# Kernel tuning notes

Hardware: AMD Instinct MI355X
Metric: run time of the kernel (lower is better)

## Reference

```python
"""Hybrid chunk-causal streaming-encoder layer with Hymba-style parallel head groups.

Per layer i:
  x += 1/2 * SwiGLU(RMSNorm(x))                                  (macaron half-FFN #1)
  h = RMSNorm(x);  [u | q | k | v] = h @ w_in                    (one combined input projection)
  y_ssm = GLU(S5(u))                                             (diagonal complex SSM head group)
  y_sb  = StickBreakingAttention(QKNorm(q), QKNorm(k), v)        (stick-breaking head group)
  x += concat(RMSNorm(y_ssm), RMSNorm(y_sb)) @ w_out             (one output projection)
  x += 1/2 * SwiGLU(RMSNorm(x))                                  (macaron half-FFN #2)
  x += RMSNorm((p[i] @ w_ple_proj) * sigmoid(RMSNorm(x) @ w_ple_gate))   (per-layer embedding)
Inputs: x (BATCH, SEQ, D_MODEL) f32, p (DEPTH, BATCH, SEQ, PLE_DIM) f32, parameters stacked over DEPTH.
Output: (BATCH, SEQ, D_MODEL).
"""
import math
import jax
import jax.numpy as jnp
from jax import lax

D_MODEL = 2048
BATCH = 8
SEQ = 4096
DEPTH = 1

CHUNK = 64
PLE_DIM = 256
MIX_WIDTH = D_MODEL
SSM_WIDTH = MIX_WIDTH // 2
SSM_GROUP = 16
SSM_GROUPS = SSM_WIDTH // SSM_GROUP
SSM_STATE = 64
SB_WIDTH = MIX_WIDTH - SSM_WIDTH
SB_HEAD_DIM = 128
SB_HEADS = SB_WIDTH // SB_HEAD_DIM
Q_BLOCK = 128
D_FF = ((8 * D_MODEL // 3 + 255) // 256) * 256
EPS = 1e-6
DT_MIN = 1e-3
DT_MAX = 1e-1
LAMBDA_RE_MAX = -1e-4


def rms_norm(x, gain):
    xf = x.astype(jnp.float32)
    y = xf * lax.rsqrt(jnp.mean(xf * xf, axis=-1, keepdims=True) + EPS)
    return (y * gain.astype(jnp.float32)).astype(x.dtype)


def swiglu(h, w_gate, w_up, w_down):
    return (jax.nn.silu(h @ w_gate) * (h @ w_up)) @ w_down


def _ssm_combine(left, right):
    a_l, b_l = left
    a_r, b_r = right
    return a_l * a_r, a_r * b_l + b_r


def s5_mixer(u, lam_re, lam_im, b_re, b_im, c_re, c_im, log_dt, d_skip, w_glu, b_glu):
    """u: (B, L, SSM_WIDTH) -> (B, L, SSM_WIDTH). Groups of 16 channels share one 64-dim complex diagonal state."""
    bsz, seq, _ = u.shape
    f32 = jnp.float32
    lam = lax.complex(jnp.minimum(lam_re.astype(f32), LAMBDA_RE_MAX), lam_im.astype(f32))
    dt = jnp.exp(log_dt.astype(f32))[:, None]
    lam_bar = jnp.exp(lam * dt)
    b_bar = ((lam_bar - 1.0) / lam)[:, :, None] * lax.complex(b_re.astype(f32), b_im.astype(f32))
    c = lax.complex(c_re.astype(f32), c_im.astype(f32))
    d = d_skip.astype(f32).reshape(SSM_GROUPS, SSM_GROUP)
    n_chunks = seq // CHUNK
    u_c = u.astype(f32).reshape(bsz, n_chunks, CHUNK, SSM_GROUPS, SSM_GROUP).transpose(1, 0, 2, 3, 4)
    a_chunk = jnp.broadcast_to(lam_bar, (bsz, CHUNK, SSM_GROUPS, SSM_STATE))

    def step(state, u_k):
        bu = jnp.einsum("bcgh,gph->bcgp", u_k, b_bar)
        a_cum, s_in = lax.associative_scan(_ssm_combine, (a_chunk, bu), axis=1)
        s = s_in + a_cum * state[:, None]
        y = jnp.real(jnp.einsum("bcgp,ghp->bcgh", s, c)) + d * u_k
        return s[:, -1], y

    state0 = jnp.zeros((bsz, SSM_GROUPS, SSM_STATE), jnp.complex64)
    _, y = lax.scan(step, state0, u_c)
    y = y.transpose(1, 0, 2, 3, 4).reshape(bsz, seq, SSM_WIDTH)
    z = jax.nn.gelu(y)
    out = z * jax.nn.sigmoid(z @ w_glu.astype(f32) + b_glu.astype(f32))
    return out.astype(u.dtype)


def stick_breaking_attention(q, k, v):
    """q, k, v: (B, H, L, Dh) -> (B, H, L, Dh). Strictly causal stick-breaking weights, no softmax, no positions."""
    f32 = jnp.float32
    seq = q.shape[2]
    scale = SB_HEAD_DIM ** -0.5
    qf, kf, vf = q.astype(f32), k.astype(f32), v.astype(f32)
    outs = []
    for blk in range(seq // Q_BLOCK):
        q0 = blk * Q_BLOCK
        k_end = q0 + Q_BLOCK
        z = jnp.einsum("bhqd,bhkd->bhqk", qf[:, :, q0:k_end], kf[:, :, :k_end]) * scale
        q_pos = q0 + jnp.arange(Q_BLOCK)[:, None]
        k_pos = jnp.arange(k_end)[None, :]
        before = k_pos < q_pos
        log_keep = jnp.where(before, jax.nn.log_sigmoid(-z), 0.0)
        log_pass = lax.cumsum(log_keep, axis=3, reverse=True) - log_keep
        w = jnp.where(before, jnp.exp(jax.nn.log_sigmoid(z) + log_pass), 0.0)
        outs.append(jnp.einsum("bhqk,bhkd->bhqd", w, vf[:, :, :k_end]))
    return jnp.concatenate(outs, axis=2).astype(q.dtype)


def setup_inputs(seed: int = 0) -> dict:
    key = jax.random.key(seed)
    ks = iter(jax.random.split(key, 40))
    D, F = D_MODEL, D_FF
    G, H, P = SSM_GROUPS, SSM_GROUP, SSM_STATE

    def nrm(shape, scale):
        return scale * jax.random.normal(next(ks), shape, jnp.float32)

    def gain(n):
        return 1.0 + nrm((DEPTH, n), 0.02)

    n_idx = jnp.arange(P, dtype=jnp.float32)
    return {
        "x": nrm((BATCH, SEQ, D), 1.0),
        "p": nrm((DEPTH, BATCH, SEQ, PLE_DIM), 1.0),
        "ffn1_norm": gain(D),
        "ffn1_w_gate": nrm((DEPTH, D, F), D ** -0.5),
        "ffn1_w_up": nrm((DEPTH, D, F), D ** -0.5),
        "ffn1_w_down": nrm((DEPTH, F, D), F ** -0.5),
        "mix_norm": gain(D),
        "w_in": nrm((DEPTH, D, SSM_WIDTH + 3 * SB_WIDTH), D ** -0.5),
        "ssm_lambda_re": -0.5 + nrm((DEPTH, G, P), 0.01),
        "ssm_lambda_im": math.pi * jnp.broadcast_to(n_idx, (DEPTH, G, P)) + nrm((DEPTH, G, P), 0.01),
        "ssm_b_re": nrm((DEPTH, G, P, H), (2 * H) ** -0.5),
        "ssm_b_im": nrm((DEPTH, G, P, H), (2 * H) ** -0.5),
        "ssm_c_re": nrm((DEPTH, G, H, P), (2 * P) ** -0.5),
        "ssm_c_im": nrm((DEPTH, G, H, P), (2 * P) ** -0.5),
        "ssm_log_dt": jax.random.uniform(next(ks), (DEPTH, G), jnp.float32, math.log(DT_MIN), math.log(DT_MAX)),
        "ssm_d": nrm((DEPTH, SSM_WIDTH), 1.0),
        "ssm_w_glu": nrm((DEPTH, SSM_WIDTH, SSM_WIDTH), SSM_WIDTH ** -0.5),
        "ssm_b_glu": nrm((DEPTH, SSM_WIDTH), 0.01),
        "q_norm": gain(SB_HEAD_DIM),
        "k_norm": gain(SB_HEAD_DIM),
        "out_norm_ssm": gain(SSM_WIDTH),
        "out_norm_sb": gain(SB_WIDTH),
        "w_out": nrm((DEPTH, MIX_WIDTH, D), MIX_WIDTH ** -0.5),
        "ffn2_norm": gain(D),
        "ffn2_w_gate": nrm((DEPTH, D, F), D ** -0.5),
        "ffn2_w_up": nrm((DEPTH, D, F), D ** -0.5),
        "ffn2_w_down": nrm((DEPTH, F, D), F ** -0.5),
        "ple_norm": gain(D),
        "w_ple_gate": nrm((DEPTH, D, D), D ** -0.5),
        "w_ple_proj": nrm((DEPTH, PLE_DIM, D), PLE_DIM ** -0.5),
        "ple_post_norm": gain(D),
    }


def reference(x, p, ffn1_norm, ffn1_w_gate, ffn1_w_up, ffn1_w_down, mix_norm, w_in,
              ssm_lambda_re, ssm_lambda_im, ssm_b_re, ssm_b_im, ssm_c_re, ssm_c_im,
              ssm_log_dt, ssm_d, ssm_w_glu, ssm_b_glu, q_norm, k_norm,
              out_norm_ssm, out_norm_sb, w_out, ffn2_norm, ffn2_w_gate, ffn2_w_up,
              ffn2_w_down, ple_norm, w_ple_gate, w_ple_proj, ple_post_norm):
    bsz, seq, _ = x.shape
    for i in range(DEPTH):
        x = x + 0.5 * swiglu(rms_norm(x, ffn1_norm[i]), ffn1_w_gate[i], ffn1_w_up[i], ffn1_w_down[i])

        h = rms_norm(x, mix_norm[i])
        proj = h @ w_in[i]
        u = proj[..., :SSM_WIDTH]
        q = proj[..., SSM_WIDTH:SSM_WIDTH + SB_WIDTH].reshape(bsz, seq, SB_HEADS, SB_HEAD_DIM)
        k = proj[..., SSM_WIDTH + SB_WIDTH:SSM_WIDTH + 2 * SB_WIDTH].reshape(bsz, seq, SB_HEADS, SB_HEAD_DIM)
        v = proj[..., SSM_WIDTH + 2 * SB_WIDTH:].reshape(bsz, seq, SB_HEADS, SB_HEAD_DIM)

        y_ssm = s5_mixer(u, ssm_lambda_re[i], ssm_lambda_im[i], ssm_b_re[i], ssm_b_im[i],
                         ssm_c_re[i], ssm_c_im[i], ssm_log_dt[i], ssm_d[i], ssm_w_glu[i], ssm_b_glu[i])

        q = rms_norm(q, q_norm[i]).transpose(0, 2, 1, 3)
        k = rms_norm(k, k_norm[i]).transpose(0, 2, 1, 3)
        y_sb = stick_breaking_attention(q, k, v.transpose(0, 2, 1, 3))
        y_sb = y_sb.transpose(0, 2, 1, 3).reshape(bsz, seq, SB_WIDTH)

        mixed = jnp.concatenate([rms_norm(y_ssm, out_norm_ssm[i]), rms_norm(y_sb, out_norm_sb[i])], axis=-1)
        x = x + mixed @ w_out[i]

        x = x + 0.5 * swiglu(rms_norm(x, ffn2_norm[i]), ffn2_w_gate[i], ffn2_w_up[i], ffn2_w_down[i])

        gate = jax.nn.sigmoid(rms_norm(x, ple_norm[i]) @ w_ple_gate[i])
        e = (p[i] @ w_ple_proj[i]) * gate
        x = x + rms_norm(e, ple_post_norm[i])
    return x
```

## Files before the change

kernel.hip:

```cpp
#include <hip/hip_runtime.h>
#include <hip/hip_cooperative_groups.h>
#include <cstdio>
#include <cstdint>
namespace cg = cooperative_groups;
namespace pg8 {
#define PG8_LAS __attribute__((address_space(3)))
typedef unsigned short bf16_t;
typedef short bf16x8 __attribute__((ext_vector_type(8)));
typedef float f32x4 __attribute__((ext_vector_type(4)));
typedef unsigned u32x4 __attribute__((ext_vector_type(4)));
constexpr int BM = 256, BK = 64, HALF = 128, HTB = HALF * BK * 2  , STAGE_BYTES = 8 * HTB, NXCD = 8, WGM = 8;

__host__ __device__ __forceinline__ int lds_byte(int r, int c) { const int st = (r >> 4) * 2 + (c >> 5), rr = r & 15, cc = c & 31, ob = rr * 64 + cc * 2; return st * 1024 + (ob ^ (((ob >> 9) & 1) << 5)); }
__host__ __device__ __forceinline__ void stage_rc(int b, int& R, int& C) { const int st = b / 1024, sb = b % 1024, swz = sb ^ (((sb >> 9) & 1) << 5); R = (st >> 1) * 16 + swz / 64; C = (st & 1) * 32 + (swz % 64) / 2; }
__host__ __device__ __forceinline__ int perm32(int rho) { const int n = rho >> 4, i = rho & 15; return 8 * (i >> 2) + 4 * n + (i & 3); }

struct Unit { int pm, pn, kh, par; };
struct Gemm { const bf16_t* A; const bf16_t* Bt; int M, N, K, KU; };

struct StaticOrder {
    int nM, nN, nwg, G, c;
    __host__ __device__ void init(int M, int N, int G_, int c_) { nM = M / BM; nN = N / BM; nwg = nM * nN; G = G_; c = c_; }
    __host__ __device__ bool next(int i, Unit& u) const {
        const long L = (long)i * G + c; if (L >= nwg) return false;
// ... 356 lines not shown
#undef PG8_SB
#undef PG8_STAGE
#undef PG8_LDA
#undef PG8_LDB
#undef PG8_MMA
#undef PG8_WAIT_V
#undef PG8_WAIT_L
#undef PG8_BAR
#undef PG8_SCHED
}
}
constexpr int NWAVES = 8, NTHREADS = 512;
constexpr int DM = 2048, NB = 8, SEQ = 4096, MROWS = NB * SEQ, FF = 5632, PLE = 256;
constexpr int SSMW = 1024, NG = 64, GH = 16, NP = 64, SBW = 1024, NHEAD = 8, HD = 128, NIN = 4096;
constexpr size_t MiB = 1u << 20;
constexpr size_t WS_STAT = 0;
constexpr size_t WS_BAR = 960 * 1024;
constexpr int BAR_WORDS = 3456;
constexpr size_t WS_LAM8 = 1 * MiB;
constexpr size_t WS_SSMMAT = 2 * MiB;
constexpr size_t WS_WGU1 = 8 * MiB, WS_WD1 = 52 * MiB, WS_WIN = 74 * MiB, WS_WGLU = 90 * MiB, WS_WOUT = 92 * MiB, WS_WGU2 = 100 * MiB, WS_WD2 = 144 * MiB, WS_WPG = 166 * MiB, WS_WPP = 174 * MiB;
constexpr size_t WS_PB = 176 * MiB;
constexpr size_t WS_XB = 192 * MiB;
constexpr size_t WS_YMIX = 320 * MiB;
constexpr size_t WS_ACT = 448 * MiB;
constexpr size_t WS_UG = WS_ACT, WS_Q = WS_ACT + 64 * MiB, WS_K = WS_ACT + 128 * MiB, WS_V = WS_ACT + 192 * MiB, WS_Z = WS_ACT + 256 * MiB, WS_E = WS_ACT;
constexpr size_t WS_XB8 = 832 * MiB;
constexpr size_t WS_END = 896 * MiB;
enum { ST_SS1 = 0, ST_SS2, ST_SSM, ST_SB, ST_SS3, ST_SS4, ST_SSE, ST_N };
constexpr int RING_BYTES = 131072, XCH_OFF = RING_BYTES, LDS_BYTES = 147456;

#define GAS __attribute__((address_space(1)))
#define LAS __attribute__((address_space(3)))
typedef unsigned short bf16;
typedef unsigned v4u __attribute__((ext_vector_type(4)));
typedef unsigned v2u __attribute__((ext_vector_type(2)));
typedef float f32x4 __attribute__((ext_vector_type(4)));
typedef short bf16x8 __attribute__((ext_vector_type(8)));
#define LDS_WAIT() asm volatile("s_waitcnt lgkmcnt(0)" ::: "memory")
using pg8::cvt_pk_bf16;
__device__ __forceinline__ float wave_sum(float v) {
#pragma unroll
    for (int o = 1; o < 64; o <<= 1) v += __shfl_xor(v, o);
    return v;
}
__device__ __forceinline__ f32x4 mfma16(bf16x8 a, bf16x8 b, f32x4 c) { return __builtin_amdgcn_mfma_f32_16x16x32_bf16(a, b, c, 0, 0, 0); }

#ifndef MK_DUP
#define MK_DUP 0u
#endif
constexpr int P0_REP = 1 + (int)(MK_DUP & 1u), P4_REP = 1 + (int)((MK_DUP >> 4) & 1u);
__device__ __forceinline__ void tr_item(const float* W, int K, int N, const float* gain, bf16* WT, int k0, int n0, int dstrow, LAS float* scr, int lane, float f8s) {
    const int c4 = lane & 15, r0 = lane >> 4;
#pragma unroll 4
    for (int i = 0; i < 16; ++i) { const int kk = 4 * i + r0; f32x4 v = *(const GAS f32x4*)(W + (size_t)(k0 + kk) * N + n0 + 4 * c4); if (gain) v = v * gain[k0 + kk];
        *(LAS f32x4*)(scr + kk * 64 + 4 * (c4 ^ (2 * ((kk >> 3) & 7)))) = v; }
    LDS_WAIT(); asm volatile("" ::: "memory");
    const int c = lane & 7;
#pragma unroll
    for (int ps = 0; ps < 2; ++ps) { const int ng = (lane >> 3) + 8 * ps; f32x4 v[8];
#pragma unroll
        for (int j = 0; j < 8; ++j) v[j] = *(const LAS f32x4*)(scr + (8 * c + j) * 64 + 4 * (ng ^ (2 * c)));
#pragma unroll
        for (int i = 0; i < 4; ++i) {
            if (f8s != 0.f) { v2u o8; o8.x = pg8::pack4_fp8(v[0][i] * f8s, v[1][i] * f8s, v[2][i] * f8s, v[3][i] * f8s); o8.y = pg8::pack4_fp8(v[4][i] * f8s, v[5][i] * f8s, v[6][i] * f8s, v[7][i] * f8s);
                *(GAS v2u*)((GAS unsigned char*)WT + (size_t)(dstrow + 4 * ng + i) * K + k0 + 8 * c) = o8; continue; }
            v4u o; o.x = cvt_pk_bf16(v[0][i], v[1][i]); o.y = cvt_pk_bf16(v[2][i], v[3][i]); o.z = cvt_pk_bf16(v[4][i], v[5][i]); o.w = cvt_pk_bf16(v[6][i], v[7][i]);
            *(GAS v4u*)(WT + (size_t)(dstrow + 4 * ng + i) * K + k0 + 8 * c) = o; } }
    LDS_WAIT(); asm volatile("" ::: "memory");
}

struct In {
    const float *x, *p, *ffn1_norm, *ffn1_wg, *ffn1_wu, *ffn1_wd, *mix_norm, *w_in, *lam_re, *lam_im, *b_re, *b_im, *c_re, *c_im, *log_dt, *ssm_d, *w_glu, *b_glu, *q_norm, *k_norm,
        *on_ssm, *on_sb, *w_out, *ffn2_norm, *ffn2_wg, *ffn2_wu, *ffn2_wd, *ple_norm, *w_pg, *w_pp, *ple_post;
};

__device__ __forceinline__ void ssm_build(const In& in, unsigned char* ws, LAS unsigned char* lds, int g, int tid) {
    LAS float* PW = (LAS float*)lds;
    LAS float* CO = PW + 9 * 64 * 2;
    LAS float* CB = CO + 64 * 2;
    LAS float* KT = CB + 64 * 16 * 2;
    LAS float* CR = KT + 2048; LAS float* CI = CR + 1024;
    for (int i = tid; i < 1024; i += NTHREADS) { CR[i] = in.c_re[g * 1024 + i]; CI[i] = in.c_im[g * 1024 + i]; }
    if (tid < 64) {
        const int p = tid; const float dt = expf(in.log_dt[g]); const float lr = fminf(in.lam_re[g * 64 + p], -1e-4f), li = in.lam_im[g * 64 + p];
        const float a = lr * dt, th = li * dt; float s1, c1; sincosf(th, &s1, &c1); const float ea = expf(a);
        const float l1r = ea * c1, l1i = ea * s1;
        float pr = 1.f, pi = 0.f;
#pragma unroll
        for (int t = 0; t <= 8; ++t) { PW[(t * 64 + p) * 2] = pr; PW[(t * 64 + p) * 2 + 1] = pi; const float nr = pr * l1r - pi * l1i, ni = pr * l1i + pi * l1r; pr = nr; pi = ni; }
        float* l8 = (float*)(ws + WS_LAM8) + (g * 64 + p) * 2; l8[0] = PW[(8 * 64 + p) * 2]; l8[1] = PW[(8 * 64 + p) * 2 + 1];
        const float sh = sinf(0.5f * th); const float nr = expm1f(a) * c1 - 2.f * sh * sh, ni = l1i;
        const float den = 1.f / (lr * lr + li * li);
        CO[p * 2] = (nr * lr + ni * li) * den; CO[p * 2 + 1] = (ni * lr - nr * li) * den;
    }
    __syncthreads();
    for (int i = tid; i < 1024; i += NTHREADS) { const int p = i >> 4; const float br = in.b_re[g * 1024 + i], bi = in.b_im[g * 1024 + i], cr = CO[p * 2], ci = CO[p * 2 + 1];
        CB[i * 2] = cr * br - ci * bi; CB[i * 2 + 1] = cr * bi + ci * br; }
    __syncthreads();
    for (int i = tid; i < 2048; i += NTHREADS) { const int tau = i >> 8, h = (i >> 4) & 15, h2 = i & 15; float s = 0.f;
        for (int p = 0; p < 64; ++p) { const float cr = CR[h * 64 + p], ci = CI[h * 64 + p], pr = PW[(tau * 64 + p) * 2], pi = PW[(tau * 64 + p) * 2 + 1];
            const float wr = cr * pr - ci * pi, wi = cr * pi + ci * pr; s += wr * CB[(p * 16 + h2) * 2] - wi * CB[(p * 16 + h2) * 2 + 1]; }
        KT[i] = s; }
    __syncthreads();
    bf16* Ms = (bf16*)(ws + WS_SSMMAT) + (size_t)g * 3 * 16384; bf16* Mi = Ms + 16384; bf16* Mo = Mi + 16384;
    for (int i = tid; i < 16384; i += NTHREADS) { const int r = i >> 7, c = i & 127;
        { const int p = r & 63, s = c >> 4, h2 = c & 15; const float pr = PW[((7 - s) * 64 + p) * 2], pi = PW[((7 - s) * 64 + p) * 2 + 1], br = CB[(p * 16 + h2) * 2], bi = CB[(p * 16 + h2) * 2 + 1];
          const float v = (r < 64) ? (pr * br - pi * bi) : (pr * bi + pi * br); Ms[i] = (bf16)(cvt_pk_bf16(v, 0.f) & 0xffffu); }
        { const int t = r >> 4, h = r & 15, s = c >> 4, h2 = c & 15; float v = 0.f; if (s <= t) { v = KT[((t - s) * 16 + h) * 16 + h2]; if (r == c) v += in.ssm_d[g * 16 + h]; } Mi[i] = (bf16)(cvt_pk_bf16(v, 0.f) & 0xffffu); }
        { const int t = r >> 4, h = r & 15, p = c & 63; const float cr = CR[h * 64 + p], ci = CI[h * 64 + p], pr = PW[((t + 1) * 64 + p) * 2], pi = PW[((t + 1) * 64 + p) * 2 + 1];
          const float v = (c < 64) ? (cr * pr - ci * pi) : -(cr * pi + ci * pr); Mo[i] = (bf16)(cvt_pk_bf16(v, 0.f) & 0xffffu); }
    }
    __syncthreads();
}

__device__ __forceinline__ void p0_prologue(const In& in, float* out, unsigned char* ws, LAS unsigned char* lds, int tid, int lane, int wave) {
    const int G = gridDim.x, bx = blockIdx.x;
    if (bx == 0) { unsigned* bw = (unsigned*)(ws + WS_BAR); for (int i = tid; i < BAR_WORDS; i += NTHREADS) bw[i] = 0u; }
    for (int g = bx; g < NG; g += G) ssm_build(in, ws, lds, g, tid);
    { float* st = (float*)(ws + WS_STAT) + MROWS; for (int i = bx * NTHREADS + tid; i < (ST_N - 1) * MROWS; i += G * NTHREADS) st[i] = 0.f; }
    LAS float* scr = (LAS float*)(lds + wave * 16384);
    const int gw = bx * NWAVES + wave, NGW = G * NWAVES;
    constexpr int I_GU = (DM / 64) * (FF / 64), I_D = (FF / 64) * (DM / 64), I_IN = (DM / 64) * (NIN / 64), I_GLU = (SSMW / 64) * (SSMW / 64), I_SQ = (DM / 64) * (DM / 64), I_PP = (PLE / 64) * (DM / 64);
    constexpr int NITEMS = 4 * I_GU + 2 * I_D + I_IN + I_GLU + 2 * I_SQ + I_PP;
#define TR_ITEM(NI, Wp, Kd, Nd, gainp, dstoff, MODE, F8S) \
        if (r < (NI)) { const int nbk = (Nd) / 64, kb = r / nbk, nb = r % nbk, k0 = 64 * kb, n0 = 64 * nb; \
            const int dr = (MODE) == 0 ? n0 : (n0 / 128) * 256 + (n0 % 128) + ((MODE) == 2 ? 128 : 0); \
            tr_item((Wp), (Kd), (Nd), (gainp), (bf16*)(ws + (dstoff)), k0, n0, dr, scr, lane, (F8S)); continue; } r -= (NI);
    for (int it = gw; it < NITEMS * P0_REP; it += NGW) {
        int r = it % NITEMS;
        TR_ITEM(I_GU, in.ffn1_wg, DM, FF, in.ffn1_norm, WS_WGU1, 1, 0.f)
        TR_ITEM(I_GU, in.ffn1_wu, DM, FF, in.ffn1_norm, WS_WGU1, 2, 0.f)
        TR_ITEM(I_D, in.ffn1_wd, FF, DM, (const float*)nullptr, WS_WD1, 0, 0.f)
        TR_ITEM(I_IN, in.w_in, DM, NIN, in.mix_norm, WS_WIN, 0, 0.f)
        TR_ITEM(I_GLU, in.w_glu, SSMW, SSMW, (const float*)nullptr, WS_WGLU, 0, 0.f)
        TR_ITEM(I_SQ, in.w_out, DM, DM, (k0 < 1024 ? in.on_ssm : in.on_sb - 1024), WS_WOUT, 0, 0.f)
        TR_ITEM(I_GU, in.ffn2_wg, DM, FF, in.ffn2_norm, WS_WGU2, 1, pg8::F8_W_SCALE)
        TR_ITEM(I_GU, in.ffn2_wu, DM, FF, in.ffn2_norm, WS_WGU2, 2, pg8::F8_W_SCALE)
        TR_ITEM(I_D, in.ffn2_wd, FF, DM, (const float*)nullptr, WS_WD2, 0, 0.f)
        TR_ITEM(I_SQ, in.w_pg, DM, DM, in.ple_norm, WS_WPG, 0, 0.f)
        TR_ITEM(I_PP, in.w_pp, PLE, DM, (const float*)nullptr, WS_WPP, 0, 0.f)
    }
#undef TR_ITEM
    { bf16* XB = (bf16*)(ws + WS_XB); float* ss1 = (float*)(ws + WS_STAT) + ST_SS1 * MROWS;
      for (int mm = gw; mm < MROWS * P0_REP; mm += NGW) { const int m = mm % MROWS; const GAS f32x4* xr = (const GAS f32x4*)(in.x + (size_t)m * DM) + lane; GAS v2u* o = (GAS v2u*)(XB + (size_t)m * DM) + lane; float s = 0.f;
#pragma unroll
          for (int j = 0; j < 8; ++j) { const f32x4 v = xr[64 * j]; s += (v.x * v.x + v.y * v.y) + (v.z * v.z + v.w * v.w); v2u w; w.x = cvt_pk_bf16(v.x, v.y); w.y = cvt_pk_bf16(v.z, v.w); o[64 * j] = w; }
          s = wave_sum(s); if (lane == 0) ss1[m] = s; } }
    { const GAS f32x4* ps = (const GAS f32x4*)in.p; GAS v2u* o = (GAS v2u*)(ws + WS_PB);
      for (int i = bx * NTHREADS + tid; i < MROWS * PLE / 4; i += G * NTHREADS) { const f32x4 v = ps[i]; v2u w; w.x = cvt_pk_bf16(v.x, v.y); w.y = cvt_pk_bf16(v.z, v.w); o[i] = w; } }
}

constexpr int SSM_DROW = 132, SSM_SROW = 136;
__device__ __forceinline__ void ssm_unit(unsigned char* ws, LAS unsigned char* lds, int b, int g, int lane, int wave) {
    const int r16 = lane & 15, q4 = lane >> 4;
    LAS float* DL = (LAS float*)lds; LAS bf16* S0 = (LAS bf16*)(lds + 64 * SSM_DROW * 4);
    const bf16* Ms = (const bf16*)(ws + WS_SSMMAT) + (size_t)g * 3 * 16384; const bf16* Mi = Ms + 16384; const bf16* Mo = Mi + 16384;
    bf16x8 aS[4], aI[4], aO[4];
#pragma unroll
    for (int ks = 0; ks < 4; ++ks) { const int o = (16 * wave + r16) * 128 + 32 * ks + 8 * q4; aS[ks] = *(const bf16x8*)(Ms + o); aI[ks] = *(const bf16x8*)(Mi + o); aO[ks] = *(const bf16x8*)(Mo + o); }
    const bf16* ug = (const bf16*)(ws + WS_UG) + (size_t)(b * 64 + g) * 4096 * 16;
    bf16* zb = (bf16*)(ws + WS_Z) + (size_t)b * 4096 * 1024 + g * 16;
    const float* l8 = (const float*)(ws + WS_LAM8) + (g * 64 + lane) * 2; const float l8r = l8[0], l8i = l8[1];
    float sre = 0.f, sim = 0.f;
    bf16x8 bu[4][4];
#define SSM_LOADU(SEG) do { _Pragma("unroll") for (int nt = 0; nt < 4; ++nt) { const int n = 64 * (SEG) + 16 * nt + r16; _Pragma("unroll") for (int ks = 0; ks < 4; ++ks) \
        bu[nt][ks] = *(const bf16x8*)(ug + (size_t)(n * 8 + 2 * ks + (q4 >> 1)) * 16 + 8 * (q4 & 1)); } } while (0)
    SSM_LOADU(0);
    for (int seg = 0; seg < 8; ++seg) {
        f32x4 ay[4];
#pragma unroll
        for (int nt = 0; nt < 4; ++nt) { f32x4 acc = {0.f, 0.f, 0.f, 0.f}, accy = {0.f, 0.f, 0.f, 0.f};
#pragma unroll
            for (int ks = 0; ks < 4; ++ks) { acc = mfma16(aS[ks], bu[nt][ks], acc); accy = mfma16(aI[ks], bu[nt][ks], accy); }
            *(LAS f32x4*)(DL + (16 * nt + r16) * SSM_DROW + 16 * wave + 4 * q4) = acc; ay[nt] = accy; }
        if (seg < 7) SSM_LOADU(seg + 1);
        __syncthreads();
        if (wave == 0) {
            for (int nb = 0; nb < 64; nb += 8) {
                float dr[8], di[8];
#pragma unroll
                for (int j = 0; j < 8; ++j) { dr[j] = DL[(nb + j) * SSM_DROW + lane]; di[j] = DL[(nb + j) * SSM_DROW + 64 + lane]; }
#pragma unroll
                for (int j = 0; j < 8; ++j) { S0[(nb + j) * SSM_SROW + lane] = (bf16)(cvt_pk_bf16(sre, 0.f) & 0xffffu); S0[(nb + j) * SSM_SROW + 64 + lane] = (bf16)(cvt_pk_bf16(sim, 0.f) & 0xffffu);
                    const float nr = l8r * sre - l8i * sim + dr[j], ni = l8r * sim + l8i * sre + di[j]; sre = nr; sim = ni; } }
        }
        __syncthreads();
#pragma unroll
        for (int nt = 0; nt < 4; ++nt) { const int n = 64 * seg + 16 * nt + r16; f32x4 acc = ay[nt];
            bf16x8 bs[4];
#pragma unroll
            for (int ks = 0; ks < 4; ++ks) bs[ks] = *(const LAS bf16x8*)(S0 + (16 * nt + r16) * SSM_SROW + 32 * ks + 8 * q4);
#pragma unroll
            for (int ks = 0; ks < 4; ++ks) acc = mfma16(aO[ks], bs[ks], acc);
            f32x4 z;
#pragma unroll
            for (int e = 0; e < 4; ++e) { const float y = acc[e]; const float t = 1.5957691216057308f * (y + 0.044715f * y * y * y); z[e] = y * __builtin_amdgcn_rcpf(1.0f + __builtin_amdgcn_exp2f(-1.4426950408889634f * t)); }
            v2u w; w.x = cvt_pk_bf16(z[0], z[1]); w.y = cvt_pk_bf16(z[2], z[3]);
            *(v2u*)(zb + (size_t)(n * 8 + wave) * 1024 + 4 * q4) = w; }
    }
#undef SSM_LOADU
    __syncthreads();
}

constexpr int AT_KROW = 136, AT_VROW = 152, AT_SROW = 68, AT_PROW = 72;
constexpr int AT_KB = 64 * AT_KROW * 2, AT_VB = 64 * AT_VROW * 2, AT_BUF = AT_KB + AT_VB;
constexpr int AT_S_OFF = 2 * AT_BUF, AT_P_OFF = AT_S_OFF + 8 * 16 * AT_SROW * 4, AT_FLAG_OFF = AT_P_OFF + 8 * 16 * AT_PROW * 2;
static_assert(AT_FLAG_OFF + 64 <= RING_BYTES, "attention LDS");
constexpr float AT_THR = -152.0f;
typedef short s16x4 __attribute__((ext_vector_type(4)));
__device__ __forceinline__ s16x4 lds_tr(const LAS bf16* p) { return __builtin_bit_cast(s16x4, __builtin_amdgcn_ds_read_tr16_b64_v4i16((LAS s16x4*)p)); }
__device__ __forceinline__ void attn_unit(unsigned char* ws, LAS unsigned char* lds, int b, int h, int qb, int tid, int lane, int wave, bool do_ss) {
    const int r16 = lane & 15, q4 = lane >> 4;
    LAS float* Sw = (LAS float*)(lds + AT_S_OFF) + wave * 16 * AT_SROW; LAS bf16* Pw = (LAS bf16*)(lds + AT_P_OFF) + wave * 16 * AT_PROW;
    volatile LAS unsigned* flag = (volatile LAS unsigned*)(lds + AT_FLAG_OFF);
    const bf16* Qg = (const bf16*)(ws + WS_Q) + (size_t)b * SEQ * 1024 + h * 128;
    const bf16* Kg = (const bf16*)(ws + WS_K) + (size_t)b * SEQ * 1024 + h * 128;
    const bf16* Vg = (const bf16*)(ws + WS_V) + (size_t)b * SEQ * 1024 + h * 128;
    const int qw0 = 128 * qb + 16 * wave, qrow = qw0 + r16;
    bf16x8 qf[4];
#pragma unroll
    for (int ks = 0; ks < 4; ++ks) qf[ks] = *(const bf16x8*)(Qg + (size_t)qrow * 1024 + 32 * ks + 8 * q4);
    f32x4 o[8];
#pragma unroll
    for (int i = 0; i < 8; ++i) o[i] = (f32x4){0.f, 0.f, 0.f, 0.f};
    float carry = 0.f; bool done = false;
    const int pr0 = tid >> 4, pc = tid & 15;
    v4u kr[2], vr[2];
    int kt = 2 * qb + 1, buf = 0, it = 0;
#define AT_LOAD(KT) do { _Pragma("unroll") for (int i = 0; i < 2; ++i) { const size_t go = (size_t)(64 * (KT) + pr0 + 32 * i) * 1024 + 8 * pc; kr[i] = *(const v4u*)(Kg + go); vr[i] = *(const v4u*)(Vg + go); } } while (0)
#define AT_STAGE(B) do { _Pragma("unroll") for (int i = 0; i < 2; ++i) { const int row = pr0 + 32 * i; *(LAS v4u*)((LAS bf16*)(lds + (B) * AT_BUF) + row * AT_KROW + 8 * pc) = kr[i]; \
        *(LAS v4u*)((LAS bf16*)(lds + (B) * AT_BUF + AT_KB) + row * AT_VROW + 8 * pc) = vr[i]; } } while (0)
    AT_LOAD(kt); AT_STAGE(0);
    if (kt > 0) AT_LOAD(kt - 1);
    __syncthreads();
    for (;;) {
        const LAS bf16* Ks = (const LAS bf16*)(lds + buf * AT_BUF); const LAS bf16* Vs = (const LAS bf16*)(lds + buf * AT_BUF + AT_KB);
        const int j0 = 64 * kt;
        if (!done && j0 < qw0 + 15) {
            {
                bf16x8 ak[2][4];
#pragma unroll
                for (int ks = 0; ks < 4; ++ks) ak[0][ks] = *(const LAS bf16x8*)(Ks + r16 * AT_KROW + 32 * ks + 8 * q4);
#pragma unroll
                for (int t4 = 0; t4 < 4; ++t4) {
                    if (t4 < 3) {
#pragma unroll
                        for (int ks = 0; ks < 4; ++ks) ak[(t4 + 1) & 1][ks] = *(const LAS bf16x8*)(Ks + (16 * (t4 + 1) + r16) * AT_KROW + 32 * ks + 8 * q4); }
                    __builtin_amdgcn_sched_barrier(0);
                    f32x4 acc = {0.f, 0.f, 0.f, 0.f};
#pragma unroll
                    for (int ks = 0; ks < 4; ++ks) acc = mfma16(ak[t4 & 1][ks], qf[ks], acc);
                    *(LAS f32x4*)(Sw + r16 * AT_SROW + 16 * t4 + 4 * q4) = acc;
                    __builtin_amdgcn_sched_barrier(0); } }
            LDS_WAIT(); __builtin_amdgcn_wave_barrier();
            float lk[16], ls[16];
#pragma unroll
            for (int c = 0; c < 4; ++c) { const f32x4 sv = *(const LAS f32x4*)(Sw + r16 * AT_SROW + 16 * q4 + 4 * c);
#pragma unroll
                for (int e = 0; e < 4; ++e) { const float z2 = sv[e]; const float az = __builtin_fabsf(z2); const float ex = __builtin_amdgcn_exp2f(-az); const float sp = fmaxf(z2, 0.f) + __builtin_amdgcn_logf(1.0f + ex);
                    const bool valid = (j0 + 16 * q4 + 4 * c + e) < qrow; lk[4 * c + e] = valid ? -sp : 0.f; ls[4 * c + e] = valid ? (z2 - sp) : -1.0e30f; } }
            float run = 0.f, ps[16];
#pragma unroll
            for (int i = 15; i >= 0; --i) { ps[i] = run; run += lk[i]; }
            const float t0 = __shfl(run, r16), t1 = __shfl(run, r16 + 16), t2 = __shfl(run, r16 + 32), t3 = __shfl(run, r16 + 48);
            const float offs = (q4 < 1 ? t1 : 0.f) + (q4 < 2 ? t2 : 0.f) + (q4 < 3 ? t3 : 0.f);
            const float base = carry + offs;
            float wv[16];
#pragma unroll
            for (int i = 0; i < 16; ++i) wv[i] = __builtin_amdgcn_exp2f(ls[i] + ps[i] + base);
            carry += (t0 + t1) + (t2 + t3);
            v4u p0, p1;
            p0.x = cvt_pk_bf16(wv[0], wv[1]); p0.y = cvt_pk_bf16(wv[2], wv[3]); p0.z = cvt_pk_bf16(wv[4], wv[5]); p0.w = cvt_pk_bf16(wv[6], wv[7]);
            p1.x = cvt_pk_bf16(wv[8], wv[9]); p1.y = cvt_pk_bf16(wv[10], wv[11]); p1.z = cvt_pk_bf16(wv[12], wv[13]); p1.w = cvt_pk_bf16(wv[14], wv[15]);
            *(LAS v4u*)(Pw + r16 * AT_PROW + 16 * q4) = p0; *(LAS v4u*)(Pw + r16 * AT_PROW + 16 * q4 + 8) = p1;
            LDS_WAIT(); __builtin_amdgcn_wave_barrier();
            bf16x8 bp[2];
#pragma unroll
            for (int ks = 0; ks < 2; ++ks) bp[ks] = *(const LAS bf16x8*)(Pw + r16 * AT_PROW + 32 * ks + 8 * q4);
            const LAS bf16* vb = Vs + (8 * q4 + (r16 >> 2)) * AT_VROW + 4 * (r16 & 3);
            {
                s16x4 vlo[2][2], vhi[2][2];
#pragma unroll
                for (int ks = 0; ks < 2; ++ks) { vlo[0][ks] = lds_tr(vb + 32 * ks * AT_VROW); vhi[0][ks] = lds_tr(vb + (32 * ks + 4) * AT_VROW); }
#pragma unroll
                for (int dt = 0; dt < 8; ++dt) {
                    if (dt < 7) {
#pragma unroll
                        for (int ks = 0; ks < 2; ++ks) { vlo[(dt + 1) & 1][ks] = lds_tr(vb + 32 * ks * AT_VROW + 16 * (dt + 1)); vhi[(dt + 1) & 1][ks] = lds_tr(vb + (32 * ks + 4) * AT_VROW + 16 * (dt + 1)); } }
                    __builtin_amdgcn_sched_barrier(0);
#pragma unroll
                    for (int ks = 0; ks < 2; ++ks) { const bf16x8 av = __builtin_shufflevector(vlo[dt & 1][ks], vhi[dt & 1][ks], 0, 1, 2, 3, 4, 5, 6, 7); o[dt] = mfma16(av, bp[ks], o[dt]); }
                    __builtin_amdgcn_sched_barrier(0); } }
            done = __all(carry < AT_THR);
        }
        if (kt > 0) { AT_STAGE(buf ^ 1); if (kt > 1) AT_LOAD(kt - 2); }
        if (lane == 0) flag[(it & 1) * 8 + wave] = (!done && kt > 0) ? 1u : 0u;
        __syncthreads();
        unsigned any = 0;
#pragma unroll
        for (int i = 0; i < 8; ++i) any |= flag[(it & 1) * 8 + i];
        if (!any) break;
        --kt; buf ^= 1; ++it;
    }
#undef AT_LOAD
#undef AT_STAGE
    bf16* Y = (bf16*)(ws + WS_YMIX) + (size_t)(b * SEQ + qrow) * 2048 + 1024 + h * 128 + 4 * q4;
    float q = 0.f;
#pragma unroll
    for (int dt = 0; dt < 8; ++dt) { v2u w; w.x = cvt_pk_bf16(o[dt][0], o[dt][1]); w.y = cvt_pk_bf16(o[dt][2], o[dt][3]); *(v2u*)(Y + 16 * dt) = w; q += (o[dt][0] * o[dt][0] + o[dt][1] * o[dt][1]) + (o[dt][2] * o[dt][2] + o[dt][3] * o[dt][3]); }
    q += __shfl_xor(q, 16); q += __shfl_xor(q, 32);
    if (q4 == 0 && do_ss) atomicAdd((float*)(ws + WS_STAT) + ST_SB * MROWS + b * SEQ + qrow, q);
    __syncthreads();
}

#define XB_TMO      128
#define XB_XCNT(j)  (256  + 64 * (j))
#define XB_XSUB(j)  (1280 + 64 * (j))
#define XB_XGEN(j)  (2304 + 64 * (j))
#define XB_TOP      3328
#define XB_TOPGEN   3392
#define XCD_BAR_WORDS 3456
#define XB_SPIN_CAP (1u << 18)

__device__ __forceinline__ unsigned xb_ld(unsigned* p)              { return __hip_atomic_load(p, __ATOMIC_RELAXED, __HIP_MEMORY_SCOPE_AGENT); }
__device__ __forceinline__ unsigned xb_add(unsigned* p, unsigned v) { return __hip_atomic_fetch_add(p, v, __ATOMIC_RELAXED, __HIP_MEMORY_SCOPE_AGENT); }
__device__ __forceinline__ unsigned xb_xcc_id() { return (unsigned)__builtin_amdgcn_s_getreg((3 << 11) | 20) & 0xFu; }
#define XB_SPIN(cond, bar) do { unsigned _sp = 0; while (cond) { __builtin_amdgcn_s_sleep(1); \
    if ((++_sp & 255u) == 0u) { if (xb_ld(&(bar)[XB_TMO])) break; if (_sp > XB_SPIN_CAP) { atomicAdd(&(bar)[XB_TMO], 1u); break; } } } } while (0)

struct XcdBarrier {
    unsigned* bar; unsigned x;
    volatile LAS unsigned* st;
};

__device__ __forceinline__ XcdBarrier xcd_barrier_post(unsigned* bar, volatile LAS unsigned* st) {
    XcdBarrier b; b.bar = bar; b.x = xb_xcc_id(); b.st = st;
    if (threadIdx.x == 0) (void)xb_add(&bar[XB_XCNT(b.x)], 1u);
    return b;
}
__device__ __forceinline__ void xcd_barrier_complete(unsigned* bar, unsigned x, unsigned& nloc, unsigned& nx) {
    const unsigned G = gridDim.x * gridDim.y * gridDim.z;
    unsigned sum, cnt, mine, sp = 0u;
    for (;;) {
        sum = 0u; cnt = 0u; mine = 0u;
#pragma unroll
        for (unsigned j = 0; j < 16; ++j) { const unsigned c = xb_ld(&bar[XB_XCNT(j)]); sum += c; cnt += (c > 0u) ? 1u : 0u; mine = (j == x) ? c : mine; }
        if (sum == G) break;
        __builtin_amdgcn_s_sleep(1);
        if ((++sp & 255u) == 0u) { if (xb_ld(&bar[XB_TMO])) break; if (sp > XB_SPIN_CAP) { atomicAdd(&bar[XB_TMO], 1u); break; } }
    }
    nloc = mine > 0u ? mine : 1u; nx = cnt > 0u ? cnt : 1u;
}

__device__ __forceinline__ void xcd_barrier(const XcdBarrier& b) {
    asm volatile("s_waitcnt vmcnt(0)" ::: "memory");
    __syncthreads();
    if (threadIdx.x == 0) {
        unsigned* bar = b.bar;
        __builtin_amdgcn_s_waitcnt(0);
        unsigned nloc = b.st[0], nx = b.st[1];
        if (nloc == 0u) { xcd_barrier_complete(bar, b.x, nloc, nx); b.st[0] = nloc; b.st[1] = nx; }
        const unsigned old = xb_add(&bar[XB_XSUB(b.x)], 1u);
        const unsigned gen = old / nloc;
        if (old + 1u == (gen + 1u) * nloc) {
            __builtin_amdgcn_fence(__ATOMIC_RELEASE, "agent");
            asm volatile("s_waitcnt vmcnt(0)" ::: "memory");
            const unsigned og = xb_add(&bar[XB_TOP], 1u);
            const unsigned tg = og / nx;
            if (og + 1u == (tg + 1u) * nx) xb_add(&bar[XB_TOPGEN], 1u);
            else XB_SPIN(xb_ld(&bar[XB_TOPGEN]) == tg, bar);
            __builtin_amdgcn_fence(__ATOMIC_ACQUIRE, "agent");
            xb_add(&bar[XB_XGEN(b.x)], 1u);
            asm volatile("s_waitcnt vmcnt(0)" ::: "memory");
        } else {
            XB_SPIN(xb_ld(&bar[XB_XGEN(b.x)]) == gen, bar);
            __builtin_amdgcn_fence(__ATOMIC_ACQUIRE, "agent");
            asm volatile("s_waitcnt vmcnt(0)" ::: "memory");
        }
    }
    __syncthreads();
}

static_assert(BAR_WORDS == XCD_BAR_WORDS, "barrier words");
struct Args { const float* in[31]; float* out; unsigned char* ws; };
#ifndef MK_PHASE_MASK
#define MK_PHASE_MASK 0xFFFFFFFFu
#endif
__global__ void __launch_bounds__(NTHREADS, 2) mk_fwd(Args args) {
    extern __shared__ __attribute__((aligned(16))) unsigned char lds_raw[];
    LAS unsigned char* lds = (LAS unsigned char*)lds_raw;
    cg::grid_group grid = cg::this_grid();
    volatile LAS unsigned* bar_st = (volatile LAS unsigned*)(lds + XCH_OFF + 12288);
    if (threadIdx.x < 2) bar_st[threadIdx.x] = 0u;
    __syncthreads();
    const int wave_s = __builtin_amdgcn_readfirstlane(threadIdx.x >> 6);
#define FRESH_IDS unsigned ones_ = ~0u; asm volatile("" : "+s"(ones_)); const int lane = (int)__builtin_amdgcn_mbcnt_hi(ones_, __builtin_amdgcn_mbcnt_lo(ones_, 0u)), wave = wave_s, tid = wave * 64 + lane; (void)tid; (void)lane; (void)wave;
    const int G = gridDim.x, bx = blockIdx.x;
    unsigned char* ws = args.ws; float* out = args.out;
    In in;
    in.x = args.in[0]; in.p = args.in[1]; in.ffn1_norm = args.in[2]; in.ffn1_wg = args.in[3]; in.ffn1_wu = args.in[4]; in.ffn1_wd = args.in[5]; in.mix_norm = args.in[6]; in.w_in = args.in[7];
    in.lam_re = args.in[8]; in.lam_im = args.in[9]; in.b_re = args.in[10]; in.b_im = args.in[11]; in.c_re = args.in[12]; in.c_im = args.in[13]; in.log_dt = args.in[14]; in.ssm_d = args.in[15];
    in.w_glu = args.in[16]; in.b_glu = args.in[17]; in.q_norm = args.in[18]; in.k_norm = args.in[19]; in.on_ssm = args.in[20]; in.on_sb = args.in[21]; in.w_out = args.in[22];
    in.ffn2_norm = args.in[23]; in.ffn2_wg = args.in[24]; in.ffn2_wu = args.in[25]; in.ffn2_wd = args.in[26]; in.ple_norm = args.in[27]; in.w_pg = args.in[28]; in.w_pp = args.in[29]; in.ple_post = args.in[30];
    float* stat = (float*)(ws + WS_STAT);
    bf16* XB = (bf16*)(ws + WS_XB); bf16* ACT = (bf16*)(ws + WS_ACT); bf16* YMIX = (bf16*)(ws + WS_YMIX);
#define PH(k) ((MK_PHASE_MASK >> (k)) & 1u)
#ifndef MK_DUP
#define MK_DUP 0u
#endif
#define NREP(k) (1 + (int)((MK_DUP >> (k)) & 1u))

    { FRESH_IDS p0_prologue(in, out, ws, lds, tid, lane, wave); }
    grid.sync();
    const XcdBarrier xbar = xcd_barrier_post((unsigned*)(ws + WS_BAR), bar_st);
    for (int rep_ = 0; rep_ < NREP(1); ++rep_) { pg8::Gemm g{XB, (const bf16*)(ws + WS_WGU1), MROWS, 2 * FF, DM, DM}; pg8::StaticOrder S; S.init(MROWS, 2 * FF, G, bx);
        pg8::EpiSwiGLU<false> E{ACT, stat + ST_SS1 * MROWS, FF, (LAS float*)(lds + XCH_OFF), 1.0f}; pg8::gemm_phase<pg8::EpiSwiGLU<false>, pg8::StaticOrder, true, true>(lds, g, S, E, wave_s); }
    xcd_barrier(xbar);
    for (int rep_ = 0; rep_ < NREP(2); ++rep_) { pg8::Gemm g{ACT, (const bf16*)(ws + WS_WD1), MROWS, DM, FF, FF}; pg8::StaticOrder S; S.init(MROWS, DM, G, bx);
        pg8::EpiResid<0, false> E{nullptr, XB, (rep_ + 1 < NREP(2)) ? nullptr : stat + ST_SS2 * MROWS, nullptr, nullptr, nullptr, 0.5f}; pg8::gemm_phase<pg8::EpiResid<0, false>, pg8::StaticOrder, true, true, true>(lds, g, S, E, wave_s); }
    xcd_barrier(xbar);
    for (int rep_ = 0; rep_ < NREP(3); ++rep_) { pg8::Gemm g{XB, (const bf16*)(ws + WS_WIN), MROWS, NIN, DM, DM}; pg8::StaticOrder S; S.init(MROWS, NIN, G, bx);
        pg8::EpiWin E{stat + ST_SS2 * MROWS, (bf16*)(ws + WS_UG), (bf16*)(ws + WS_Q), (bf16*)(ws + WS_K), (bf16*)(ws + WS_V), in.q_norm, in.k_norm, (LAS float*)(lds + XCH_OFF)};
        pg8::gemm_phase<pg8::EpiWin, pg8::StaticOrder, true, true>(lds, g, S, E, wave_s); }
    xcd_barrier(xbar);
    { FRESH_IDS
        for (int itt = bx; itt < (512 + 2048) * P4_REP; itt += G) { const int it = itt % (512 + 2048);
            if (it < 512) ssm_unit(ws, lds, it >> 6, it & 63, lane, wave);
            else { const int a = it - 512; attn_unit(ws, lds, a >> 8, (a >> 5) & 7, a & 31, tid, lane, wave, itt >= (512 + 2048) * (P4_REP - 1)); }
        }
    }
    xcd_barrier(xbar);
    if (PH(5)) { pg8::Gemm g{(const bf16*)(ws + WS_Z), (const bf16*)(ws + WS_WGLU), MROWS, SSMW, SSMW, SSMW}; pg8::StaticOrder S; S.init(MROWS, SSMW, G, bx);
        pg8::EpiGlu E{(const bf16*)(ws + WS_Z), in.b_glu, YMIX, stat + ST_SSM * MROWS}; pg8::gemm_phase<pg8::EpiGlu, pg8::StaticOrder, true, true>(lds, g, S, E, wave_s); }
    xcd_barrier(xbar);
    if (PH(6)) { pg8::Gemm g{YMIX, (const bf16*)(ws + WS_WOUT), MROWS, DM, DM, DM / 2}; pg8::SplitOrder S; S.base.init(MROWS, DM, G, bx);
        pg8::EpiResid<1, false, false, true> E{nullptr, XB, stat + ST_SS3 * MROWS, stat + ST_SSM * MROWS, stat + ST_SB * MROWS, ws + WS_XB8, 0.f}; pg8::gemm_phase<pg8::EpiResid<1, false, false, true>, pg8::SplitOrder, true, true>(lds, g, S, E, wave_s); }
    xcd_barrier(xbar);
    if (PH(7)) { pg8::Gemm g{(const bf16*)(ws + WS_XB8), (const bf16*)(ws + WS_WGU2), MROWS, 2 * FF, DM / 2, DM / 2}; pg8::StaticOrder S; S.init(MROWS, 2 * FF, G, bx);
        pg8::EpiSwiGLU<false, true> E{ACT, stat + ST_SS3 * MROWS, FF, (LAS float*)(lds + XCH_OFF), 1.0f / (pg8::F8_X_SCALE * pg8::F8_W_SCALE)}; pg8::gemm_phase<pg8::EpiSwiGLU<false, true>, pg8::StaticOrder, true, true, false, true>(lds, g, S, E, wave_s); }
    xcd_barrier(xbar);
    if (PH(8)) { pg8::Gemm g{ACT, (const bf16*)(ws + WS_WD2), MROWS, DM, FF, FF}; pg8::StaticOrder S; S.init(MROWS, DM, G, bx);
        pg8::EpiResid<0, false> E{nullptr, XB, stat + ST_SS4 * MROWS, nullptr, nullptr, nullptr, 0.5f}; pg8::gemm_phase<pg8::EpiResid<0, false>, pg8::StaticOrder, true, true, true>(lds, g, S, E, wave_s); }
    xcd_barrier(xbar);
    if (PH(9)) { pg8::Gemm g{(const bf16*)(ws + WS_PB), (const bf16*)(ws + WS_WPP), MROWS, DM, PLE, PLE}; pg8::StaticOrder S; S.init(MROWS, DM, G, bx);
        pg8::EpiPlain E{YMIX, DM}; pg8::gemm_phase<pg8::EpiPlain, pg8::StaticOrder, true, true>(lds, g, S, E, wave_s); }
    asm volatile("s_waitcnt vmcnt(0)" ::: "memory"); __syncthreads();
    if (PH(10)) { pg8::Gemm g{XB, (const bf16*)(ws + WS_WPG), MROWS, DM, DM, DM}; pg8::StaticOrder S; S.init(MROWS, DM, G, bx);
        pg8::EpiPle E{YMIX, stat + ST_SS4 * MROWS, (bf16*)(ws + WS_E), stat + ST_SSE * MROWS}; pg8::gemm_phase<pg8::EpiPle, pg8::StaticOrder, true, true>(lds, g, S, E, wave_s); }
    xcd_barrier(xbar);
    if (PH(11)) { FRESH_IDS const bf16* E = (const bf16*)(ws + WS_E); const float* sse = stat + ST_SSE * MROWS; const int gw = bx * NWAVES + wave, NGW = G * NWAVES;
        for (int m = gw; m < MROWS; m += NGW) { const float r = pg8::rstd_of(sse[m], 1.0f / 2048.0f); GAS f32x4* xr = (GAS f32x4*)(out + (size_t)m * DM) + lane; const GAS v2u* xbr = (const GAS v2u*)(XB + (size_t)m * DM) + lane; const GAS v2u* er = (const GAS v2u*)(E + (size_t)m * DM) + lane;
            const GAS f32x4* gp = (const GAS f32x4*)in.ple_post + lane;
#pragma unroll
            for (int j = 0; j < 8; ++j) { const v2u xw = xbr[64 * j]; const v2u w = er[64 * j]; const f32x4 gg = gp[64 * j]; f32x4 v;
                v.x = pg8::bf_lo(xw.x) + pg8::bf_lo(w.x) * r * gg.x; v.y = pg8::bf_hi(xw.x) + pg8::bf_hi(w.x) * r * gg.y; v.z = pg8::bf_lo(xw.y) + pg8::bf_lo(w.y) * r * gg.z; v.w = pg8::bf_hi(xw.y) + pg8::bf_hi(w.y) * r * gg.w; xr[64 * j] = v; } } }
#undef PH
}

extern "C" void kernel_launch(void* const* d_in, const int* in_sizes, int n_in, void* d_out, int out_size, void* d_ws, size_t ws_size, hipStream_t stream) {
    static int grid = 0;
    if (grid == 0) {
        if (n_in != 31 || out_size != MROWS * DM || ws_size < WS_END) { fprintf(stderr, "kernel_launch: unexpected shapes (n_in %d, out %d, ws %zu)\n", n_in, out_size, ws_size); grid = -1; return; }
        int dev = 0, cus = 0, per_cu = 0;
        hipGetDevice(&dev); hipDeviceGetAttribute(&cus, hipDeviceAttributeMultiprocessorCount, dev);
        if (hipFuncSetAttribute((const void*)mk_fwd, hipFuncAttributeMaxDynamicSharedMemorySize, LDS_BYTES) != hipSuccess) { fprintf(stderr, "kernel_launch: hipFuncSetAttribute failed\n"); grid = -1; return; }
        if (hipOccupancyMaxActiveBlocksPerMultiprocessor(&per_cu, (const void*)mk_fwd, NTHREADS, LDS_BYTES) != hipSuccess || per_cu < 1) { fprintf(stderr, "kernel_launch: occupancy query gives %d\n", per_cu); per_cu = 1; }
        (void)hipGetLastError();
        grid = cus * 1;
    }
    if (grid < 0) return;
    Args a{};
    for (int i = 0; i < 31; ++i) a.in[i] = (const float*)d_in[i];
    a.out = (float*)d_out; a.ws = (unsigned char*)d_ws;
    void* kargs[] = {&a};
    hipError_t e = hipLaunchCooperativeKernel((const void*)mk_fwd, dim3(grid), dim3(NTHREADS), kargs, LDS_BYTES, stream);
    if (e != hipSuccess) fprintf(stderr, "kernel_launch: cooperative launch failed: %s (grid %d)\n", hipGetErrorString(e), grid);
}
```

Baseline: 4.942 ms.

## Process two SSM groups per workgroup with half-wave split per group

Each SSM work unit now handles two channel groups at once: the eight waves split into two sets of four, each set owning one group with its own LDS region. Each wave computes two column tiles, and the scan runs on one wave per sub-group, so two serial scans run in parallel. The output-projection matrix fragments are now reloaded per segment instead of held in registers. This halves the number of SSM units and the per-unit serial scan overhead, at the cost of more register pressure from doubled accumulators and repeated global loads of the output matrix.

After: 4.903 ms. No clear change (-0.8%).

```diff
diff --git a/kernel.hip b/kernel.hip
--- a/kernel.hip
+++ b/kernel.hip
@@ -532,13 +532,17 @@
 }
 
 constexpr int SSM_DROW = 132, SSM_SROW = 136;
-__device__ __forceinline__ void ssm_unit(unsigned char* ws, LAS unsigned char* lds, int b, int g, int lane, int wave) {
-    const int r16 = lane & 15, q4 = lane >> 4;
-    LAS float* DL = (LAS float*)lds; LAS bf16* S0 = (LAS bf16*)(lds + 64 * SSM_DROW * 4);
+constexpr int SSM_SUB = 64 * SSM_DROW * 4 + 64 * SSM_SROW * 2;
+static_assert(2 * SSM_SUB <= RING_BYTES, "S5 LDS");
+__device__ __forceinline__ void ssm_unit(unsigned char* ws, LAS unsigned char* lds, int b, int g0, int lane, int wave) {
+    const int r16 = lane & 15, q4 = lane >> 4, sub = wave >> 2, w4 = wave & 3, g = g0 + sub;
+    LAS float* DL = (LAS float*)(lds + sub * SSM_SUB); LAS bf16* S0 = (LAS bf16*)(lds + sub * SSM_SUB + 64 * SSM_DROW * 4);
     const bf16* Ms = (const bf16*)(ws + WS_SSMMAT) + (size_t)g * 3 * 16384; const bf16* Mi = Ms + 16384; const bf16* Mo = Mi + 16384;
-    bf16x8 aS[4], aI[4], aO[4];
-#pragma unroll
-    for (int ks = 0; ks < 4; ++ks) { const int o = (16 * wave + r16) * 128 + 32 * ks + 8 * q4; aS[ks] = *(const bf16x8*)(Ms + o); aI[ks] = *(const bf16x8*)(Mi + o); aO[ks] = *(const bf16x8*)(Mo + o); }
+    bf16x8 aS[2][4], aI[2][4];
+#pragma unroll
+    for (int ct = 0; ct < 2; ++ct)
+#pragma unroll
+        for (int ks = 0; ks < 4; ++ks) { const int o = (32 * w4 + 16 * ct + r16) * 128 + 32 * ks + 8 * q4; aS[ct][ks] = *(const bf16x8*)(Ms + o); aI[ct][ks] = *(const bf16x8*)(Mi + o); }
     const bf16* ug = (const bf16*)(ws + WS_UG) + (size_t)(b * 64 + g) * 4096 * 16;
     bf16* zb = (bf16*)(ws + WS_Z) + (size_t)b * 4096 * 1024 + g * 16;
     const float* l8 = (const float*)(ws + WS_LAM8) + (g * 64 + lane) * 2; const float l8r = l8[0], l8i = l8[1];
@@ -548,36 +552,43 @@
         bu[nt][ks] = *(const bf16x8*)(ug + (size_t)(n * 8 + 2 * ks + (q4 >> 1)) * 16 + 8 * (q4 & 1)); } } while (0)
     SSM_LOADU(0);
     for (int seg = 0; seg < 8; ++seg) {
-        f32x4 ay[4];
-#pragma unroll
-        for (int nt = 0; nt < 4; ++nt) { f32x4 acc = {0.f, 0.f, 0.f, 0.f}, accy = {0.f, 0.f, 0.f, 0.f};
-#pragma unroll
-            for (int ks = 0; ks < 4; ++ks) { acc = mfma16(aS[ks], bu[nt][ks], acc); accy = mfma16(aI[ks], bu[nt][ks], accy); }
-            *(LAS f32x4*)(DL + (16 * nt + r16) * SSM_DROW + 16 * wave + 4 * q4) = acc; ay[nt] = accy; }
+        f32x4 ay[4][2];
+#pragma unroll
+        for (int nt = 0; nt < 4; ++nt)
+#pragma unroll
+            for (int ct = 0; ct < 2; ++ct) { f32x4 acc = {0.f, 0.f, 0.f, 0.f}, accy = {0.f, 0.f, 0.f, 0.f};
+#pragma unroll
+                for (int ks = 0; ks < 4; ++ks) { acc = mfma16(aS[ct][ks], bu[nt][ks], acc); accy = mfma16(aI[ct][ks], bu[nt][ks], accy); }
+                *(LAS f32x4*)(DL + (16 * nt + r16) * SSM_DROW + 32 * w4 + 16 * ct + 4 * q4) = acc; ay[nt][ct] = accy; }
         if (seg < 7) SSM_LOADU(seg + 1);
         __syncthreads();
-        if (wave == 0) {
-            for (int nb = 0; nb < 64; nb += 8) {
-                float dr[8], di[8];
+        if (w4 == 0) {
+            for (int nb = 0; nb < 64; nb += 8) { float dr[8], di[8];
 #pragma unroll
                 for (int j = 0; j < 8; ++j) { dr[j] = DL[(nb + j) * SSM_DROW + lane]; di[j] = DL[(nb + j) * SSM_DROW + 64 + lane]; }
 #pragma unroll
                 for (int j = 0; j < 8; ++j) { S0[(nb + j) * SSM_SROW + lane] = (bf16)(cvt_pk_bf16(sre, 0.f) & 0xffffu); S0[(nb + j) * SSM_SROW + 64 + lane] = (bf16)(cvt_pk_bf16(sim, 0.f) & 0xffffu);
                     const float nr = l8r * sre - l8i * sim + dr[j], ni = l8r * sim + l8i * sre + di[j]; sre = nr; sim = ni; } }
         }
+        bf16x8 aO[2][4];
+#pragma unroll
+        for (int ct = 0; ct < 2; ++ct)
+#pragma unroll
+            for (int ks = 0; ks < 4; ++ks) aO[ct][ks] = *(const bf16x8*)(Mo + (32 * w4 + 16 * ct + r16) * 128 + 32 * ks + 8 * q4);
         __syncthreads();
 #pragma unroll
-        for (int nt = 0; nt < 4; ++nt) { const int n = 64 * seg + 16 * nt + r16; f32x4 acc = ay[nt];
-            bf16x8 bs[4];
+        for (int nt = 0; nt < 4; ++nt) { const int n = 64 * seg + 16 * nt + r16; bf16x8 bs[4];
 #pragma unroll
             for (int ks = 0; ks < 4; ++ks) bs[ks] = *(const LAS bf16x8*)(S0 + (16 * nt + r16) * SSM_SROW + 32 * ks + 8 * q4);
 #pragma unroll
-            for (int ks = 0; ks < 4; ++ks) acc = mfma16(aO[ks], bs[ks], acc);
-            f32x4 z;
-#pragma unroll
-            for (int e = 0; e < 4; ++e) { const float y = acc[e]; const float t = 1.5957691216057308f * (y + 0.044715f * y * y * y); z[e] = y * __builtin_amdgcn_rcpf(1.0f + __builtin_amdgcn_exp2f(-1.4426950408889634f * t)); }
-            v2u w; w.x = cvt_pk_bf16(z[0], z[1]); w.y = cvt_pk_bf16(z[2], z[3]);
-            *(v2u*)(zb + (size_t)(n * 8 + wave) * 1024 + 4 * q4) = w; }
+            for (int ct = 0; ct < 2; ++ct) { f32x4 acc = ay[nt][ct];
+#pragma unroll
+                for (int ks = 0; ks < 4; ++ks) acc = mfma16(aO[ct][ks], bs[ks], acc);
+                f32x4 z;
+#pragma unroll
+                for (int e = 0; e < 4; ++e) { const float y = acc[e]; const float t = 1.5957691216057308f * (y + 0.044715f * y * y * y); z[e] = y * __builtin_amdgcn_rcpf(1.0f + __builtin_amdgcn_exp2f(-1.4426950408889634f * t)); }
+                v2u w; w.x = cvt_pk_bf16(z[0], z[1]); w.y = cvt_pk_bf16(z[2], z[3]);
+                *(v2u*)(zb + (size_t)(n * 8 + 2 * w4 + ct) * 1024 + 4 * q4) = w; } }
     }
 #undef SSM_LOADU
     __syncthreads();
@@ -805,9 +816,10 @@
         pg8::gemm_phase<pg8::EpiWin, pg8::StaticOrder, true, true>(lds, g, S, E, wave_s); }
     xcd_barrier(xbar);
     { FRESH_IDS
-        for (int itt = bx; itt < (512 + 2048) * P4_REP; itt += G) { const int it = itt % (512 + 2048);
-            if (it < 512) ssm_unit(ws, lds, it >> 6, it & 63, lane, wave);
-            else { const int a = it - 512; attn_unit(ws, lds, a >> 8, (a >> 5) & 7, a & 31, tid, lane, wave, itt >= (512 + 2048) * (P4_REP - 1)); }
+        for (int itt = bx; itt < (256 + 2048) * P4_REP; itt += G) { const int it = itt % (256 + 2048);
+            unsigned o2_ = ~0u; asm volatile("" : "+s"(o2_)); const int lane2 = (int)__builtin_amdgcn_mbcnt_hi(o2_, __builtin_amdgcn_mbcnt_lo(o2_, 0u)), tid2 = wave * 64 + lane2;
+            if (it < 256) ssm_unit(ws, lds, it >> 5, 2 * (it & 31), lane2, wave);
+            else { const int a = it - 256; attn_unit(ws, lds, a >> 8, (a >> 5) & 7, a & 31, tid2, lane2, wave, itt >= (256 + 2048) * (P4_REP - 1)); }
         }
     }
     xcd_barrier(xbar);
```
